# Kernel tuning notes

Measured on AMD Instinct MI355X. Metric: run time of the kernel, lower is better.

Reference implementation:

```python
import jax, jax.numpy as jnp
from jax import lax
import numpy as np

D_MODEL = 1024
BATCH = 8
SEQ = 2048
DEPTH = 2

N_GROUPS = 4
GROUP_HEADS = 4
GROUP_WIDTH = D_MODEL // N_GROUPS
HEAD_DIM = GROUP_WIDTH // GROUP_HEADS
MIX_WIDTH = N_GROUPS * GROUP_WIDTH
CONV_WIDTH = 3
RWKV_DECAY_RANK = 64
RWKV_ICLR_RANK = 64
RWKV_GATE_RANK = 128
RWKV_GN_EPS = 64e-5
RET_CHUNK = 128
MLA_Q_RANK = 384
MLA_KV_RANK = 128
MLA_NOPE = 64
MLA_ROPE = 32
MLA_V = 64
ATTN_BLOCK = 128
D_FF = 2816
ROPE_BASE = 10000.0
NORM_EPS = 1e-6
MAX_POS_OFFSET = 4096
IN_SPLITS = (
    GROUP_WIDTH, GROUP_WIDTH, GROUP_WIDTH,
    GROUP_WIDTH, GROUP_WIDTH, GROUP_WIDTH,
    RWKV_DECAY_RANK, RWKV_DECAY_RANK,
    RWKV_ICLR_RANK, RWKV_ICLR_RANK,
    RWKV_GATE_RANK,
    GROUP_WIDTH, GROUP_WIDTH, GROUP_WIDTH, GROUP_WIDTH,
    MLA_Q_RANK, MLA_KV_RANK + MLA_ROPE,
)
IN_WIDTH = sum(IN_SPLITS)


def rmsnorm(x, g):
    xf = x.astype(jnp.float32)
    y = xf * lax.rsqrt(jnp.mean(xf * xf, axis=-1, keepdims=True) + NORM_EPS)
    return (y * g.astype(jnp.float32)).astype(x.dtype)


def swiglu(x, w_gate, w_up, w_down):
    return (jax.nn.silu(x @ w_gate) * (x @ w_up)) @ w_down


def rope(x, pos):
    half = x.shape[-1] // 2
    inv = ROPE_BASE ** (-jnp.arange(half, dtype=jnp.float32) / half)
    ang = pos.astype(jnp.float32)[:, :, None, None] * inv
    cos, sin = jnp.cos(ang), jnp.sin(ang)
    xf = x.astype(jnp.float32)
    x1, x2 = xf[..., :half], xf[..., half:]
    return jnp.concatenate([x1 * cos - x2 * sin, x1 * sin + x2 * cos], axis=-1).astype(x.dtype)


def heads(t):
    b, s, _ = t.shape
    return t.reshape(b, s, GROUP_HEADS, HEAD_DIM).astype(jnp.float32)


def short_conv_mixer(x_in, b_gate, c_gate, conv_w):
    u = c_gate * x_in
    y = lax.conv_general_dilated(
        u, conv_w[:, None, :].astype(u.dtype), window_strides=(1,), padding=[(1, 1)],
        dimension_numbers=('NWC', 'WIO', 'NWC'), feature_group_count=GROUP_WIDTH)
    return b_gate * y


def rwkv7_scan(r, k, v, kk, a, decay, reverse):
    xs = tuple(jnp.moveaxis(t, 1, 0) for t in (r, k, v, kk, a, decay))
    b, _, h, n = r.shape

    def step(S, inp):
        r_t, k_t, v_t, kk_t, a_t, w_t = inp
        sa = jnp.einsum('bhvk,bhk->bhv', S, -kk_t)
        S = (S * w_t[:, :, None, :] + sa[..., None] * (kk_t * a_t)[:, :, None, :]
             + v_t[..., None] * k_t[:, :, None, :])
        return S, jnp.einsum('bhvk,bhk->bhv', S, r_t)

    S0 = jnp.zeros((b, h, n, n), jnp.float32)
    _, y = lax.scan(step, S0, xs, reverse=reverse)
    return jnp.moveaxis(y, 0, 1)


def rwkv7_mixer(r, k, v, wd_f, wd_b, ad_f, ad_b, gd, w0_f, w0_b, w2_f, w2_b,
                a0_f, a0_b, a2_f, a2_b, g2, k_k, k_a, r_k, lnx_g, lnx_b):
    b, s, _ = r.shape
    g = jax.nn.sigmoid(gd) @ g2
    kk = heads(k * k_k)
    kk = kk / jnp.maximum(jnp.sqrt(jnp.sum(kk * kk, axis=-1, keepdims=True)), 1e-12)
    rh, vh = heads(r), heads(v)
    y = jnp.zeros_like(rh)
    k_sum = jnp.zeros_like(rh)
    for wd, ad, w0, w2, a0, a2, rev in ((wd_f, ad_f, w0_f, w2_f, a0_f, a2_f, False),
                                        (wd_b, ad_b, w0_b, w2_b, a0_b, a2_b, True)):
        w_log = -jax.nn.softplus(-(w0 + jnp.tanh(wd) @ w2)) - 0.5
        decay = jnp.exp(-jnp.exp(w_log.astype(jnp.float32)))
        a = jax.nn.sigmoid(a0 + ad @ a2)
        k_dir = heads(k * (1.0 + (a - 1.0) * k_a))
        y = y + rwkv7_scan(rh, k_dir, vh, kk, heads(a), heads(decay), rev)
        k_sum = k_sum + k_dir
    mu = jnp.mean(y, axis=-1, keepdims=True)
    var = jnp.mean(jnp.square(y - mu), axis=-1, keepdims=True)
    yn = ((y - mu) * lax.rsqrt(var + RWKV_GN_EPS)).reshape(b, s, GROUP_WIDTH)
    yn = yn * lnx_g.astype(jnp.float32) + lnx_b.astype(jnp.float32)
    bonus = (jnp.sum(rh * k_sum * r_k.astype(jnp.float32), axis=-1, keepdims=True) * vh).reshape(b, s, GROUP_WIDTH)
    return (yn + bonus).astype(r.dtype) * g


def retention_mixer(q, k, v, g, pos, gn_g):
    b, s, _ = q.shape
    nc, C = s // RET_CHUNK, RET_CHUNK
    qh = rope(q.reshape(b, s, GROUP_HEADS, HEAD_DIM), pos)
    kh = rope(k.reshape(b, s, GROUP_HEADS, HEAD_DIM), pos) * (HEAD_DIM ** -0.5)
    vh = v.reshape(b, s, GROUP_HEADS, HEAD_DIM)
    chunk = lambda t: t.reshape(b, nc, C, GROUP_HEADS, HEAD_DIM).transpose(0, 3, 1, 2, 4).astype(jnp.float32)
    qc, kc, vc = chunk(qh), chunk(kh), chunk(vh)
    log_gamma = jnp.log(1.0 - 2.0 ** (-5.0 - jnp.arange(GROUP_HEADS, dtype=jnp.float32)))
    idx = jnp.arange(C, dtype=jnp.float32)
    intra_decay = jnp.exp(log_gamma[:, None, None] * jnp.abs(idx[:, None] - idx[None, :]))
    dec_start = jnp.exp(log_gamma[:, None] * idx)[None, :, None, :, None]
    dec_end = jnp.exp(log_gamma[:, None] * (C - idx))[None, :, None, :, None]
    chunk_decay = jnp.exp(log_gamma * C)[None, :, None, None]
    scores = jnp.einsum('bhnid,bhnjd->bhnij', qc, kc) * intra_decay[None, :, None]
    o = jnp.einsum('bhnij,bhnjd->bhnid', scores, vc)
    kv_f = jnp.einsum('bhnjd,bhnje->nbhde', kc * dec_end, vc)
    kv_b = jnp.einsum('bhnjd,bhnje->nbhde', kc * dec_start, vc)

    def step(R, summ):
        return R * chunk_decay + summ, R

    R0 = jnp.zeros((b, GROUP_HEADS, HEAD_DIM, HEAD_DIM), jnp.float32)
    _, R_f = lax.scan(step, R0, kv_f)
    _, R_b = lax.scan(step, R0, kv_b, reverse=True)
    o = (o + dec_start * jnp.einsum('bhnid,nbhde->bhnie', qc, R_f)
         + dec_end * jnp.einsum('bhnid,nbhde->bhnie', qc, R_b))
    o = o.transpose(0, 2, 3, 1, 4).reshape(b, s, GROUP_HEADS, HEAD_DIM)
    o = o * lax.rsqrt(jnp.mean(o * o, axis=-1, keepdims=True) + NORM_EPS)
    o = o.reshape(b, s, GROUP_WIDTH) * gn_g.astype(jnp.float32)
    return jax.nn.silu(g) * o.astype(q.dtype)


def mla_mixer(q_a, kv_a, pos, q_a_norm, q_b, kv_a_norm, kv_b):
    b, s, _ = q_a.shape
    q = (rmsnorm(q_a, q_a_norm) @ q_b).reshape(b, s, GROUP_HEADS, MLA_NOPE + MLA_ROPE)
    q_nope, q_rope = q[..., :MLA_NOPE], rope(q[..., MLA_NOPE:], pos)
    c_kv, k_rope = kv_a[..., :MLA_KV_RANK], kv_a[..., MLA_KV_RANK:]
    kv = (rmsnorm(c_kv, kv_a_norm) @ kv_b).reshape(b, s, GROUP_HEADS, MLA_NOPE + MLA_V)
    k_nope, v = kv[..., :MLA_NOPE], kv[..., MLA_NOPE:]
    k_rope = rope(k_rope[:, :, None, :], pos)[:, :, 0]
    scale = (MLA_NOPE + MLA_ROPE) ** -0.5
    nb = s // ATTN_BLOCK
    blocks = lambda t: t.reshape(b, nb, ATTN_BLOCK, GROUP_HEADS, t.shape[-1]).transpose(1, 0, 2, 3, 4)

    def attend(blk):
        qn, qr = blk
        sc = jnp.einsum('bqhd,bkhd->bhqk', qn, k_nope) + jnp.einsum('bqhr,bkr->bhqk', qr, k_rope)
        p = jax.nn.softmax(sc.astype(jnp.float32) * scale, axis=-1)
        return jnp.einsum('bhqk,bkhd->bqhd', p.astype(v.dtype), v)

    o = lax.map(attend, (blocks(q_nope), blocks(q_rope)))
    return o.transpose(1, 0, 2, 3, 4).reshape(b, s, GROUP_WIDTH)


def setup_inputs(seed: int = 0) -> dict:
    key = jax.random.key(seed)
    ks = iter(jax.random.split(key, 48))
    L, W, H, N = DEPTH, GROUP_WIDTH, GROUP_HEADS, HEAD_DIM
    f32 = jnp.float32

    def nrm(shape):
        return jax.random.normal(next(ks), shape, f32)

    def dense(shape, fan_in, scale=1.0):
        return nrm(shape) * (scale * fan_in ** -0.5)

    def gain(shape):
        return 1.0 + 0.02 * nrm(shape)

    decay_base = jnp.tile(jnp.linspace(-6.0, -1.0, N, dtype=f32), H)
    x = nrm((BATCH, SEQ, D_MODEL))
    offsets = jax.random.randint(next(ks), (BATCH, 1), 0, MAX_POS_OFFSET, dtype=jnp.int32)
    positions = offsets + jnp.arange(SEQ, dtype=jnp.int32)[None, :]
    return {
        'x': x,
        'positions': positions,
        'ffn1_norm': gain((L, D_MODEL)),
        'ffn1_w_gate': dense((L, D_MODEL, D_FF), D_MODEL),
        'ffn1_w_up': dense((L, D_MODEL, D_FF), D_MODEL),
        'ffn1_w_down': dense((L, D_FF, D_MODEL), D_FF),
        'mix_norm': gain((L, D_MODEL)),
        'w_in': dense((L, D_MODEL, IN_WIDTH), D_MODEL),
        'w_out': dense((L, MIX_WIDTH, D_MODEL), MIX_WIDTH),
        'conv_w': dense((L, CONV_WIDTH, W), CONV_WIDTH),
        'rwkv_w0_f': decay_base + 0.1 * nrm((L, W)),
        'rwkv_w0_b': decay_base + 0.1 * nrm((L, W)),
        'rwkv_w2_f': dense((L, RWKV_DECAY_RANK, W), RWKV_DECAY_RANK, 0.1),
        'rwkv_w2_b': dense((L, RWKV_DECAY_RANK, W), RWKV_DECAY_RANK, 0.1),
        'rwkv_a0_f': 0.1 * nrm((L, W)),
        'rwkv_a0_b': 0.1 * nrm((L, W)),
        'rwkv_a2_f': dense((L, RWKV_ICLR_RANK, W), RWKV_ICLR_RANK, 0.1),
        'rwkv_a2_b': dense((L, RWKV_ICLR_RANK, W), RWKV_ICLR_RANK, 0.1),
        'rwkv_g2': dense((L, RWKV_GATE_RANK, W), RWKV_GATE_RANK),
        'rwkv_k_k': 0.85 + 0.02 * nrm((L, W)),
        'rwkv_k_a': 1.0 + 0.02 * nrm((L, W)),
        'rwkv_r_k': 0.1 * nrm((L, H, N)),
        'rwkv_lnx_g': gain((L, W)),
        'rwkv_lnx_b': 0.01 * nrm((L, W)),
        'ret_gn_g': gain((L, W)),
        'mla_q_a_norm': gain((L, MLA_Q_RANK)),
        'mla_q_b': dense((L, MLA_Q_RANK, H * (MLA_NOPE + MLA_ROPE)), MLA_Q_RANK),
        'mla_kv_a_norm': gain((L, MLA_KV_RANK)),
        'mla_kv_b': dense((L, MLA_KV_RANK, H * (MLA_NOPE + MLA_V)), MLA_KV_RANK),
        'ffn2_norm': gain((L, D_MODEL)),
        'ffn2_w_gate': dense((L, D_MODEL, D_FF), D_MODEL),
        'ffn2_w_up': dense((L, D_MODEL, D_FF), D_MODEL),
        'ffn2_w_down': dense((L, D_FF, D_MODEL), D_FF),
        'final_norm': gain((D_MODEL,)),
    }


def reference(x, positions, ffn1_norm, ffn1_w_gate, ffn1_w_up, ffn1_w_down, mix_norm, w_in, w_out,
              conv_w, rwkv_w0_f, rwkv_w0_b, rwkv_w2_f, rwkv_w2_b, rwkv_a0_f, rwkv_a0_b, rwkv_a2_f,
              rwkv_a2_b, rwkv_g2, rwkv_k_k, rwkv_k_a, rwkv_r_k, rwkv_lnx_g, rwkv_lnx_b, ret_gn_g,
              mla_q_a_norm, mla_q_b, mla_kv_a_norm, mla_kv_b, ffn2_norm, ffn2_w_gate, ffn2_w_up,
              ffn2_w_down, final_norm):
# ... rest of the reference not shown
```

## Files before the change

kernel.hip:

```cpp
#include <hip/hip_runtime.h>
#include <hip/hip_cooperative_groups.h>
#include <cstdint>
#include <cstdio>
namespace cg = cooperative_groups;

#define LAS __attribute__((address_space(3)))
typedef unsigned short bf16_t;
typedef short bf16x8 __attribute__((ext_vector_type(8)));
typedef short s16x4 __attribute__((ext_vector_type(4)));
typedef float f32x4 __attribute__((ext_vector_type(4)));
typedef float f32x16 __attribute__((ext_vector_type(16)));
typedef float f32x2 __attribute__((ext_vector_type(2)));
typedef unsigned u32x4 __attribute__((ext_vector_type(4)));
typedef unsigned u32x2 __attribute__((ext_vector_type(2)));

constexpr int MTOK = 16384, SEQ = 2048, DM = 1024, FF = 2816, NU = 3584, INW = 3488;
constexpr float NEPS = 1e-6f;
constexpr int U_CX = 0, U_CB = 256, U_CC = 512, U_RK = 768, U_RR = 1024, U_RV = 1280, U_TQ = 1536, U_TG = 1792, U_TK = 2048,
              U_TV = 2304, U_QA = 2560, U_CKV = 2944, U_LORA = 3072, U_KR = 3456;
constexpr size_t MiB = 1u << 20;
constexpr size_t WS_SSQ = 0;
constexpr size_t WS_WGU1 = 1 * MiB, WS_WD1 = 12 * MiB, WS_WIN = 17 * MiB + 512 * 1024, WS_WLORA = 24 * MiB + 512 * 1024, WS_WMLA = 25 * MiB + 512 * 1024;
constexpr size_t WS_WOUT = 27 * MiB, WS_WGU2 = 29 * MiB, WS_WD2 = 40 * MiB;
constexpr size_t WS_XB = 46 * MiB;
constexpr size_t WS_YF = 46 * MiB, WS_YB = 54 * MiB, WS_AB = 62 * MiB, WS_GG = 70 * MiB;
constexpr size_t WS_U = 78 * MiB;
constexpr size_t WS_EF = 190 * MiB, WS_EB = 198 * MiB, WS_AF = 206 * MiB;
constexpr size_t WS_QM = 214 * MiB, WS_KN = 226 * MiB, WS_KR = 234 * MiB, WS_VTM = 235 * MiB, WS_VTR = 243 * MiB, WS_END = 255 * MiB;
constexpr size_t WS_SSQP = 251 * MiB, WS_SQQ = 253 * MiB, WS_SQKV = 254 * MiB;
constexpr int LDS_BYTES = 147456;

struct Args { const float* in[34]; float* out; unsigned char* ws; int ph_lo, ph_hi; };

__device__ __forceinline__ unsigned f2bf(float f) { unsigned u = __float_as_uint(f); return (u + 0x7fffu + ((u >> 16) & 1u)) >> 16; }
typedef __bf16 hwbf16x2 __attribute__((ext_vector_type(2)));
__device__ __forceinline__ unsigned pk2(float lo, float hi) { const f32x2 v = {lo, hi}; return __builtin_bit_cast(unsigned, __builtin_convertvector(v, hwbf16x2)); }
__device__ __forceinline__ float bflo(unsigned w) { return __uint_as_float(w << 16); }
__device__ __forceinline__ float bfhi(unsigned w) { return __uint_as_float(w & 0xffff0000u); }
__device__ __forceinline__ u32x4 pk8(const float* v) { u32x4 w; w.x = pk2(v[0], v[1]); w.y = pk2(v[2], v[3]); w.z = pk2(v[4], v[5]); w.w = pk2(v[6], v[7]); return w; }
__device__ __forceinline__ void unpk8(u32x4 w, float* v) { v[0] = bflo(w.x); v[1] = bfhi(w.x); v[2] = bflo(w.y); v[3] = bfhi(w.y); v[4] = bflo(w.z); v[5] = bfhi(w.z); v[6] = bflo(w.w); v[7] = bfhi(w.w); }
__device__ __forceinline__ float sigmoidf_(float x) { return __builtin_amdgcn_rcpf(1.0f + __expf(-x)); }
template <int CTRL> __device__ __forceinline__ float dppf(float x) { return __int_as_float(__builtin_amdgcn_update_dpp(0, __float_as_int(x), CTRL, 0xF, 0xF, true)); }
__device__ __forceinline__ float rowsum16(float x) { x += dppf<0xB1>(x); x += dppf<0x4E>(x); x += dppf<0x124>(x); x += dppf<0x128>(x); return x; }
__device__ __forceinline__ float wavesum(float v) { for (int o = 32; o > 0; o >>= 1) v += __shfl_xor(v, o); return v; }
__device__ __forceinline__ float sum16(const float* p) { const f32x4 a = *(const f32x4*)p, b = *(const f32x4*)(p + 4), c = *(const f32x4*)(p + 8), d = *(const f32x4*)(p + 12);
    return (((a[0] + a[1]) + (a[2] + a[3])) + ((b[0] + b[1]) + (b[2] + b[3]))) + (((c[0] + c[1]) + (c[2] + c[3])) + ((d[0] + d[1]) + (d[2] + d[3]))); }
__device__ __forceinline__ float sum12(const float* p) { const f32x4 a = *(const f32x4*)p, b = *(const f32x4*)(p + 4), c = *(const f32x4*)(p + 8);
    return (((a[0] + a[1]) + (a[2] + a[3])) + ((b[0] + b[1]) + (b[2] + b[3]))) + ((c[0] + c[1]) + (c[2] + c[3])); }
__device__ __forceinline__ float sum4(const float* p) { const f32x4 a = *(const f32x4*)p; return (a[0] + a[1]) + (a[2] + a[3]); }
__device__ __forceinline__ void rope_cs(int p, float inv, float& c, float& s) {
    const float ang = (float)p * inv; const float rev = ang * 0.15915494309189535f; const float fr = rev - floorf(rev);
    c = __builtin_amdgcn_cosf(fr); s = __builtin_amdgcn_sinf(fr);
}

namespace pg8 {
constexpr int BM = 256, BK = 64, HALF = 128, HTB = HALF * BK * 2, NXCD = 8, WGM = 8;
__host__ __device__ __forceinline__ int lds_byte(int r, int c) { const int st = (r >> 4) * 2 + (c >> 5), rr = r & 15, cc = c & 31, ob = rr * 64 + cc * 2; return st * 1024 + (ob ^ (((ob >> 9) & 1) << 5)); }
__host__ __device__ __forceinline__ void stage_rc(int b, int& R, int& C) { const int st = b / 1024, sb = b % 1024, swz = sb ^ (((sb >> 9) & 1) << 5); R = (st >> 1) * 16 + swz / 64; C = (st & 1) * 32 + (swz % 64) / 2; }
__host__ __device__ __forceinline__ int perm32(int rho) { const int n = rho >> 4, i = rho & 15; return 8 * (i >> 2) + 4 * n + (i & 3); }
struct Unit { int pm, pn; };
struct Gemm { const bf16_t* A; const bf16_t* Bt; int M, N, K, lda, kseg; };
struct StaticOrder {
    int nM, nN, nwg, G, c;
    __device__ void init(int M, int N, int G_, int c_) { nM = M / BM; nN = N / BM; nwg = nM * nN; G = G_; c = c_; }
    __device__ bool next(int i, Unit& u) const {
        const long L = (long)i * G + c; if (L >= nwg) return false;
        int wgid = (int)L; { const int q = nwg / NXCD, r = nwg % NXCD, xcd = wgid % NXCD, off = wgid / NXCD; wgid = (xcd < r ? xcd * (q + 1) : r * (q + 1) + (xcd - r) * q) + off; }
        const int nig = WGM * nN, gid = wgid / nig, fm = gid * WGM, gsz = (nM - fm) < WGM ? (nM - fm) : WGM;
        u.pm = fm + ((wgid % nig) % gsz); u.pn = (wgid % nig) / gsz; return true;
    }
};
template <class Epi, class Sched>
__device__ __forceinline__ void gemm_phase(LAS unsigned char* lds, const Gemm g, const Sched& S, const Epi& E, const int tid) {
    const int wid = __builtin_amdgcn_readfirstlane(tid >> 6), lane = tid & 63, wr = wid >> 2, wc = wid & 3, fr = lane & 15, fq = lane >> 4;
    const int K = g.K, nt = K / BK;
    unsigned voffA[2], voffB[2];
#pragma unroll
    for (int i = 0; i < 2; ++i) { int R, C; stage_rc(tid * 16 + i * 8192, R, C); const int Rb = (R & ~31) + perm32(R & 31);
        voffA[i] = (unsigned)(R * g.lda + C) * 2u; voffB[i] = (unsigned)(Rb * K + C) * 2u; }
    const size_t kstep = (size_t)(BK * 2);
    const size_t hstepA = (size_t)HALF * g.lda * 2, tstepA = 2 * hstepA;
    const size_t hstepB = (size_t)HALF * K * 2, tstepB = 2 * hstepB;
    const size_t kseg = (size_t)g.kseg;
    const unsigned ldsw = (unsigned)wid * 1024u;
    const int aoff = lds_byte(wr * 64 + fr, fq * 8), boff = lds_byte(wc * 32 + fr, fq * 8);
#define KOFFA(t) ((size_t)((t) >> 2) * kseg + (size_t)((t) & 3) * kstep)
#define PG8_SA(b, h) (((b) * 2 + (h)) * HTB)
#define PG8_SB(b, h) ((4 + (b) * 2 + (h)) * HTB)
#define PG8_STAGE(bufoff, gbase, voff) do { _Pragma("unroll") for (int _i = 0; _i < 2; ++_i) { unsigned _vo = (voff)[_i]; asm volatile("" : "+v"(_vo)); \
        __builtin_amdgcn_global_load_lds((const unsigned*)((const char*)(gbase) + _vo), (LAS unsigned*)(lds + (bufoff) + ldsw + _i * 8192), 16, 0, 0); } } while (0)
#define PG8_LDA(dst, b, h) do { _Pragma("unroll") for (int m = 0; m < 4; ++m) _Pragma("unroll") for (int k = 0; k < 2; ++k) dst[m][k] = *(const LAS bf16x8*)(lds + PG8_SA(b, h) + aoff + m * 2048 + k * 1024); } while (0)
#define PG8_LDB(dst, b, h) do { _Pragma("unroll") for (int n = 0; n < 2; ++n) _Pragma("unroll") for (int k = 0; k < 2; ++k) dst[n][k] = *(const LAS bf16x8*)(lds + PG8_SB(b, h) + boff + n * 2048 + k * 1024); } while (0)
#define PG8_MMA(ai, bj, At, Bt) do { __builtin_amdgcn_s_setprio(1); _Pragma("unroll") for (int m = 0; m < 4; ++m) _Pragma("unroll") for (int n = 0; n < 2; ++n) _Pragma("unroll") for (int k = 0; k < 2; ++k) \
        acc[ai][bj][m][n] = __builtin_amdgcn_mfma_f32_16x16x32_bf16(Bt[n][k], At[m][k], acc[ai][bj][m][n], 0, 0, 0); __builtin_amdgcn_s_setprio(0); } while (0)
#define PG8_WAIT_V(n) asm volatile("s_waitcnt vmcnt(" #n ")" ::: "memory")
#define PG8_WAIT_L(n) asm volatile("s_waitcnt lgkmcnt(" #n ")" ::: "memory")
#define PG8_BAR __builtin_amdgcn_s_barrier()
#define PG8_SCHED __builtin_amdgcn_sched_barrier(0)
    Unit cur, nxt; int ui = 0;
    if (!S.next(0, cur)) return;
    f32x4 acc[2][2][4][2];
#pragma unroll
// ... 12 lines not shown
    PG8_STAGE(PG8_SB(1, 0), cB + kstep, voffB); PG8_STAGE(PG8_SA(1, 0), cA + KOFFA(1), voffA); PG8_STAGE(PG8_SB(1, 1), cB + hstepB + kstep, voffB);
    PG8_WAIT_V(6); PG8_BAR;
    for (;;) {
        const bool has_next = S.next(ui + 1, nxt);
        const char* nA = has_next ? (const char*)g.A + (size_t)nxt.pm * tstepA : cA; const char* nB = has_next ? (const char*)g.Bt + (size_t)nxt.pn * tstepB : cB;
#pragma unroll 1
        for (int t = 0; t < nt; t += 2) {
            const bool last = (t == nt - 2);
            const char* a1 = cA + KOFFA(t + 1);
            const char* a2 = last ? nA : cA + KOFFA(t + 2); const char* b2 = last ? nB : cB + (size_t)(t + 2) * kstep;
            const char* a3 = last ? nA + KOFFA(1) : cA + KOFFA(t + 3); const char* b3 = b2 + kstep;
            PG8_LDB(B0, 0, 0); PG8_LDB(B1, 0, 1); PG8_SCHED; PG8_LDA(At, 0, 0); PG8_STAGE(PG8_SA(1, 1), a1 + hstepA, voffA);
            PG8_WAIT_V(8); PG8_WAIT_L(0); PG8_BAR; PG8_MMA(0, 0, At, B0); PG8_MMA(0, 1, At, B1); PG8_BAR; PG8_SCHED;
            PG8_LDA(At, 0, 1); PG8_STAGE(PG8_SB(0, 0), b2, voffB); PG8_STAGE(PG8_SB(0, 1), b2 + hstepB, voffB); PG8_STAGE(PG8_SA(0, 0), a2, voffA);
            PG8_WAIT_V(8); PG8_WAIT_L(0); PG8_BAR; PG8_MMA(1, 0, At, B0); PG8_MMA(1, 1, At, B1); PG8_BAR; PG8_SCHED;
            PG8_LDB(B0, 1, 0); PG8_LDB(B1, 1, 1); PG8_SCHED; PG8_LDA(At, 1, 0); PG8_STAGE(PG8_SA(0, 1), a2 + hstepA, voffA);
            PG8_WAIT_V(8); PG8_WAIT_L(0); PG8_BAR; PG8_MMA(0, 0, At, B0); PG8_MMA(0, 1, At, B1); PG8_BAR; PG8_SCHED;
            PG8_LDA(At, 1, 1); PG8_STAGE(PG8_SB(1, 0), b3, voffB); PG8_STAGE(PG8_SB(1, 1), b3 + hstepB, voffB); PG8_STAGE(PG8_SA(1, 0), a3, voffA);
            PG8_WAIT_V(8); PG8_WAIT_L(0); PG8_BAR; PG8_MMA(1, 0, At, B0); PG8_MMA(1, 1, At, B1); PG8_BAR; PG8_SCHED;
        }
        if (wr == 0) PG8_BAR;
        E(acc, cur, wr, wc, fr, fq);
        if (!has_next) break;
#pragma unroll
        for (int a = 0; a < 2; ++a)
#pragma unroll
            for (int b = 0; b < 2; ++b)
#pragma unroll
                for (int m = 0; m < 4; ++m)
#pragma unroll
                    for (int n = 0; n < 2; ++n) acc[a][b][m][n] = (f32x4){0.f, 0.f, 0.f, 0.f};
        cur = nxt; cA = nA; cB = nB; ++ui;
        if (wr == 1) PG8_BAR;
    }
    PG8_WAIT_V(0);
    PG8_BAR;
#undef KOFFA
#undef PG8_SA
#undef PG8_SB
#undef PG8_STAGE
#undef PG8_LDA
#undef PG8_LDB
#undef PG8_MMA
#undef PG8_WAIT_V
#undef PG8_WAIT_L
#undef PG8_BAR
#undef PG8_SCHED
}
typedef f32x4 Acc[2][2][4][2];

struct EpiGU {
    const float* ssq; bf16_t* H;
    __device__ __forceinline__ void operator()(const Acc& acc, const Unit& u, int wr, int wc, int fr, int fq) const {
#pragma unroll
        for (int ai = 0; ai < 2; ++ai)
#pragma unroll
            for (int m = 0; m < 4; ++m) {
                const int row = u.pm * BM + ai * HALF + wr * 64 + m * 16 + fr;
                const float rs = rsqrtf(sum16(ssq + (size_t)row * 16) * (1.0f / DM) + NEPS);
                float hv[8];
#pragma unroll
                for (int n = 0; n < 2; ++n)
#pragma unroll
                    for (int j = 0; j < 4; ++j) { const float gv = acc[ai][0][m][n][j] * rs, uv = acc[ai][1][m][n][j] * rs; hv[4 * n + j] = gv * sigmoidf_(gv) * uv; }
                *(u32x4*)(H + (size_t)row * FF + u.pn * HALF + wc * 32 + fq * 8) = pk8(hv);
            }
    }
};
struct EpiRes {
    const float* xin; float* xout; bf16_t* xb; float* ssq_next; float alpha; int dry;
    __device__ __forceinline__ void operator()(const Acc& acc, const Unit& u, int wr, int wc, int fr, int fq) const {
#pragma unroll
        for (int ai = 0; ai < 2; ++ai)
#pragma unroll
            for (int m = 0; m < 4; ++m) {
                const int row = u.pm * BM + ai * HALF + wr * 64 + m * 16 + fr;
                float sq = 0.f;
#pragma unroll
                for (int bj = 0; bj < 2; ++bj) {
                    const size_t off = (size_t)row * DM + u.pn * BM + bj * HALF + wc * 32 + fq * 8;
                    f32x4 x0 = *(const f32x4*)(xin + off), x1 = *(const f32x4*)(xin + off + 4);
                    x0 += alpha * acc[ai][bj][m][0]; x1 += alpha * acc[ai][bj][m][1];
                    if (dry <= 0) { *(f32x4*)(xout + off) = x0; *(f32x4*)(xout + off + 4) = x1; }
                    float v[8] = {x0[0], x0[1], x0[2], x0[3], x1[0], x1[1], x1[2], x1[3]};
                    if (dry >= 0) *(u32x4*)(xb + off) = pk8(v);
#pragma unroll
                    for (int j = 0; j < 8; ++j) sq += v[j] * v[j];
                }
                sq += __shfl_xor(sq, 16); sq += __shfl_xor(sq, 32);
                if (fq == 0) ssq_next[(size_t)row * 16 + u.pn * 4 + wc] = sq;
            }
    }
};
struct EpiWin {
    const float* ssq; const int* pos; bf16_t* U; float* ssq_q; float* ssq_kv; bf16_t* KR; bf16_t* VTR;
    __device__ __forceinline__ void operator()(const Acc& acc, const Unit& u, int wr, int wc, int fr, int fq) const {
#pragma unroll
        for (int bj = 0; bj < 2; ++bj) {
            const int hf = 2 * u.pn + bj;
            int mode = 0;
            if (hf == 12 || hf == 13 || hf == 16 || hf == 17) mode = 1; else if (hf == 18 || hf == 19) mode = 2; else if (hf >= 20 && hf <= 22) mode = 3;
            else if (hf == 23) mode = 4; else if (hf == 24) mode = 5; else if (hf == 26) mode = 6; else if (hf == 27) mode = 7;
            float inv[4];
#pragma unroll
            for (int q = 0; q < 4; ++q) { const int n = q >> 1, pp = q & 1;
                inv[q] = (mode == 7) ? exp2f(-(float)(4 * fq + 2 * n + pp) * (13.287712379549449f / 16.0f)) : exp2f(-(float)(16 * (wc & 1) + 4 * fq + 2 * n + pp) * (13.287712379549449f / 32.0f)); }
#pragma unroll
            for (int ai = 0; ai < 2; ++ai)
#pragma unroll
                for (int m = 0; m < 4; ++m) {
                    const int row = u.pm * BM + ai * HALF + wr * 64 + m * 16 + fr;
                    const float rs = rsqrtf(sum16(ssq + (size_t)row * 16) * (1.0f / DM) + NEPS);
                    float v[8];
#pragma unroll
                    for (int n = 0; n < 2; ++n)
#pragma unroll
                        for (int j = 0; j < 4; ++j) v[4 * n + j] = acc[ai][bj][m][n][j] * rs;
                    if (mode == 1 || mode == 7) {
                        const int p = pos[row];
#pragma unroll
                        for (int q = 0; q < 4; ++q) { float c, s; rope_cs(p, inv[q], c, s); const float x1 = v[2 * q], x2 = v[2 * q + 1]; v[2 * q] = x1 * c - x2 * s; v[2 * q + 1] = x1 * s + x2 * c; }
                    } else if (mode == 5) {
#pragma unroll
                        for (int j = 0; j < 8; ++j) { const float e = __expf(2.0f * v[j]); v[j] = 1.0f - 2.0f * __builtin_amdgcn_rcpf(e + 1.0f); }
                    } else if (mode == 6) {
#pragma unroll
                        for (int j = 0; j < 8; ++j) v[j] = sigmoidf_(v[j]);
                    }
                    if (mode == 2) {
                        const int b = row >> 11, t = row & 2047, h = 2 * (hf - 18) + (wc >> 1), dv0 = 32 * (wc & 1) + 8 * fq;
                        bf16_t* vt = VTR + ((size_t)((b * 4 + h) * 64 + dv0)) * SEQ + t;
#pragma unroll
                        for (int j = 0; j < 8; ++j) vt[(size_t)j * SEQ] = (bf16_t)f2bf(v[j]);
                    } else if (mode == 7) {
                        if (wc == 0) *(u32x4*)(KR + (size_t)row * 32 + fq * 8) = pk8(v);
                    } else {
                        *(u32x4*)(U + (size_t)row * NU + hf * HALF + wc * 32 + fq * 8) = pk8(v);
                        if (mode == 3 || mode == 4) {
                            float sq = 0.f;
#pragma unroll
                            for (int j = 0; j < 8; ++j) sq += v[j] * v[j];
                            sq += __shfl_xor(sq, 16); sq += __shfl_xor(sq, 32);
                            if (fq == 0) { if (mode == 3) ssq_q[(size_t)row * 16 + (hf - 20) * 4 + wc] = sq; else ssq_kv[(size_t)row * 4 + wc] = sq; }
                        }
                    }
                    __builtin_amdgcn_sched_barrier(0);
                }
        }
    }
};
struct EpiLora {
    unsigned char* ws; const float* b0; const float* b1; const float* b2; const float* b3;
    __device__ __forceinline__ void operator()(const Acc& acc, const Unit& u, int wr, int wc, int fr, int fq) const {
        const int comp = u.pn;
        bf16_t* D = (bf16_t*)(ws + (comp < 3 ? WS_EF + (size_t)comp * 8 * MiB : WS_AB + (size_t)(comp - 3) * 8 * MiB));
        const float* B = comp == 0 ? b0 : comp == 1 ? b1 : comp == 2 ? b2 : b3;
        const float c0 = comp < 2 ? 0.6065306597126334f : 1.0f;
        const bool act = comp < 4;
#pragma unroll
        for (int bj = 0; bj < 2; ++bj) {
            const int ch = bj * HALF + wc * 32 + fq * 8;
            f32x4 bb0 = {0.f, 0.f, 0.f, 0.f}, bb1 = {0.f, 0.f, 0.f, 0.f};
            if (act) { bb0 = *(const f32x4*)(B + ch); bb1 = *(const f32x4*)(B + ch + 4); }
#pragma unroll
            for (int ai = 0; ai < 2; ++ai)
#pragma unroll
                for (int m = 0; m < 4; ++m) {
                    const int row = u.pm * BM + ai * HALF + wr * 64 + m * 16 + fr;
                    const f32x4 x0 = acc[ai][bj][m][0] + bb0, x1 = acc[ai][bj][m][1] + bb1;
                    float v[8] = {x0[0], x0[1], x0[2], x0[3], x1[0], x1[1], x1[2], x1[3]};
                    if (act) {
#pragma unroll
                        for (int j = 0; j < 8; ++j) v[j] = c0 * sigmoidf_(v[j]);
                    }
                    *(u32x4*)(D + (size_t)row * 256 + ch) = pk8(v);
                }
        }
    }
};
struct EpiMla {
    const float* ssq_q; const float* ssq_kv; const int* pos; bf16_t* QM; bf16_t* KN; bf16_t* VTM;
    __device__ __forceinline__ void operator()(const Acc& acc, const Unit& u, int wr, int wc, int fr, int fq) const {
        float inv[4];
#pragma unroll
        for (int q = 0; q < 4; ++q) inv[q] = exp2f(-(float)(4 * fq + q) * (13.287712379549449f / 16.0f));
#pragma unroll
        for (int bj = 0; bj < 2; ++bj) {
            const int n0 = u.pn * BM + bj * HALF + wc * 32;
            if (n0 >= 896) continue;
            const bool isq = n0 < 384;
            const bool isrope = isq && ((n0 >> 5) % 3 == 2);
            const int nn = n0 - 384, hh = nn >> 7, c0 = nn & 127;
#pragma unroll
            for (int ai = 0; ai < 2; ++ai)
#pragma unroll
                for (int m = 0; m < 4; ++m) {
                    const int row = u.pm * BM + ai * HALF + wr * 64 + m * 16 + fr;
                    const float rs = isq ? rsqrtf(sum12(ssq_q + (size_t)row * 16) * (1.0f / 384.0f) + NEPS) : rsqrtf(sum4(ssq_kv + (size_t)row * 4) * (1.0f / 128.0f) + NEPS);
                    float v[8];
#pragma unroll
                    for (int n = 0; n < 2; ++n)
#pragma unroll
                        for (int j = 0; j < 4; ++j) v[4 * n + j] = acc[ai][bj][m][n][j] * rs;
                    if (isq) {
                        if (isrope) { const int p = pos[row];
#pragma unroll
                            for (int q = 0; q < 4; ++q) { float c, s; rope_cs(p, inv[q], c, s); const float x1 = v[2 * q], x2 = v[2 * q + 1]; v[2 * q] = x1 * c - x2 * s; v[2 * q + 1] = x1 * s + x2 * c; } }
                        *(u32x4*)(QM + (size_t)row * 384 + n0 + fq * 8) = pk8(v);
                    } else if (c0 < 64) {
                        *(u32x4*)(KN + (size_t)row * 256 + hh * 64 + c0 + fq * 8) = pk8(v);
                    } else {
                        const int b = row >> 11, t = row & 2047, dv0 = c0 - 64 + 8 * fq;
                        bf16_t* vt = VTM + ((size_t)((b * 4 + hh) * 64 + dv0)) * SEQ + t;
#pragma unroll
                        for (int j = 0; j < 8; ++j) vt[(size_t)j * SEQ] = (bf16_t)f2bf(v[j]);
                    }
                    __builtin_amdgcn_sched_barrier(0);
                }
        }
    }
};
}

template <int MODE>
__device__ __forceinline__ void attn_unit(LAS unsigned char* lds, unsigned char* ws, const float* gn_g, int unit, const int tid, const int ocol = U_TG) {
    constexpr int DQK = MODE == 0 ? 96 : 64, NS = DQK / 16, KS = (DQK + 8) * 2, VS = 136, KBUF = 64 * KS, VBUF = 64 * VS, CPR = DQK / 8, NKC = 64 * CPR;
    const int wid = tid >> 6, lane = tid & 63, ql = lane & 31, hi = lane >> 5;
    const int b = unit >> 5, h = (unit >> 3) & 3, qb = unit & 7;
    const int tok0 = b * SEQ, qi = qb * 256 + wid * 32 + ql;
    bf16_t* U = (bf16_t*)(ws + WS_U);
    const bf16_t* QM = (const bf16_t*)(ws + WS_QM); const bf16_t* KN = (const bf16_t*)(ws + WS_KN); const bf16_t* KR = (const bf16_t*)(ws + WS_KR);
    const bf16_t* VT = (const bf16_t*)(ws + (MODE == 0 ? WS_VTM : WS_VTR)) + (size_t)((b * 4 + h) * 64) * SEQ;
    bf16x8 qf[NS];
    { const bf16_t* qrow = MODE == 0 ? QM + (size_t)(tok0 + qi) * 384 + h * 96 : U + (size_t)(tok0 + qi) * NU + U_TQ + h * 64;
#pragma unroll
      for (int s = 0; s < NS; ++s) qf[s] = *(const bf16x8*)(qrow + 16 * s + 8 * hi); }
    const int kc0 = tid, kc1 = tid + 512;
    const int vdv = tid >> 3, vcc = tid & 7;
    u32x4 kreg0, kreg1 = {0, 0, 0, 0}, vreg;
    auto kaddr = [&](int c, int j0) -> const bf16_t* {
        const int key = c / CPR, cc = c % CPR; const size_t tok = (size_t)(tok0 + j0 + key);
        if (MODE == 0) return cc < 8 ? KN + tok * 256 + h * 64 + cc * 8 : KR + tok * 32 + (cc - 8) * 8;
        return U + tok * NU + U_TK + h * 64 + cc * 8;
    };
    auto gload = [&](int j0) {
        kreg0 = *(const u32x4*)kaddr(kc0, j0);
        if (kc1 < NKC) kreg1 = *(const u32x4*)kaddr(kc1, j0);
        vreg = *(const u32x4*)(VT + (size_t)vdv * SEQ + j0 + vcc * 8);
    };
    auto lwrite = [&](int buf) {
        LAS unsigned char* kb = lds + buf * KBUF; LAS unsigned char* vb = lds + 2 * KBUF + buf * VBUF;
        *(LAS u32x4*)(kb + (kc0 / CPR) * KS + (kc0 % CPR) * 16) = kreg0;
        if (kc1 < NKC) *(LAS u32x4*)(kb + (kc1 / CPR) * KS + (kc1 % CPR) * 16) = kreg1;
        *(LAS u32x2*)(vb + vdv * VS + vcc * 16) = (u32x2){vreg.x, vreg.y};
        *(LAS u32x2*)(vb + vdv * VS + vcc * 16 + 8) = (u32x2){vreg.z, vreg.w};
    };
    f32x16 ot[2];
#pragma unroll
    for (int i = 0; i < 16; ++i) { ot[0][i] = 0.f; ot[1][i] = 0.f; }
    float mrun = -1e30f, lrun = 0.f;
    const float lgam = MODE == 1 ? log2f(1.0f - exp2f(-5.0f - (float)h)) : 0.f;
    __syncthreads();
    gload(0); lwrite(0);
    __syncthreads();
    constexpr int NT = SEQ / 64;
    for (int t = 0; t < NT; ++t) {
        const int buf = t & 1;
        if (t + 1 < NT) gload((t + 1) * 64);
        LAS unsigned char* kb = lds + buf * KBUF; LAS unsigned char* vb = lds + 2 * KBUF + buf * VBUF;
        f32x16 st[2];
// ... 369 lines not shown
        ((volatile LAS unsigned*)(lds + PTAB_OFF + 512))[0] = 0u; ((volatile LAS unsigned*)(lds + PTAB_OFF + 512))[1] = 0u;
    }
    __syncthreads();
    { const XcdBarrier xb0 = xcd_barrier_post((unsigned*)a.ws, (volatile LAS unsigned*)(lds + PTAB_OFF + 512)); if (threadIdx.x == 0) ((volatile LAS unsigned*)(lds + PTAB_OFF + 512))[2] = xb0.x; }
    __syncthreads();
    const int ph_lo = a.ph_lo, ph_hi = a.ph_hi;
#define INP(i) ((const float*)ldptr(ptab, (i)))

    for (int ph = ph_lo; ph < ph_hi; ++ph) {
        unsigned char* ws = (unsigned char*)ldptr(ptab, 35);
        float* const outp = (float*)ldptr(ptab, 34);
        const int* pos = (const int*)INP(1);
        int tid = threadIdx.x; asm volatile("" : "+v"(tid));
        const int wid = tid >> 6, lane = tid & 63;
        const long gtid = (long)bid * 512 + tid, gth = (long)nb * 512;
        float* ssq = (float*)(ws + WS_SSQP);
        float* sqq = (float*)(ws + WS_SQQ); float* sqkv = (float*)(ws + WS_SQKV);
#define SSQI(i) (ssq + (size_t)((i) & 1) * MTOK * 16)
        bf16_t* XB = (bf16_t*)(ws + WS_XB); bf16_t* U = (bf16_t*)(ws + WS_U);
        if (PHON(0) && ph == 0) {
          for (int rep = 0; rep < NREP(0); ++rep) {
            for (int row = bid * 8 + wid; row < MTOK; row += nb * 8) {
                const float* xr = INP(0) + (size_t)row * DM; float sq = 0.f;
#pragma unroll
                for (int i = 0; i < 2; ++i) {
                    const int c = i * 512 + lane * 8;
                    const f32x4 x0 = *(const f32x4*)(xr + c), x1 = *(const f32x4*)(xr + c + 4);
                    float v[8] = {x0[0], x0[1], x0[2], x0[3], x1[0], x1[1], x1[2], x1[3]};
#pragma unroll
                    for (int j = 0; j < 8; ++j) sq += v[j] * v[j];
                    *(u32x4*)(XB + (size_t)row * DM + c) = pk8(v);
                }
                sq = wavesum(sq);
                if (lane == 0) { float* sp = ssq + (size_t)row * 16; *(f32x4*)sp = (f32x4){sq, 0.f, 0.f, 0.f}; *(f32x4*)(sp + 4) = (f32x4){0.f, 0.f, 0.f, 0.f}; *(f32x4*)(sp + 8) = (f32x4){0.f, 0.f, 0.f, 0.f}; *(f32x4*)(sp + 12) = (f32x4){0.f, 0.f, 0.f, 0.f}; }
            }
            convert_region_a(ptab, 0, gtid, gth);
            if (nb < 256) convert_region_b(ptab, 0, gtid, gth);
          }
        } else if (PHON(1) && ph == 19) {
            const float* fg = INP(33);
            for (int row = bid * 8 + wid; row < MTOK; row += nb * 8) {
                float* xr = outp + (size_t)row * DM;
                f32x4 xv[4]; float sq = 0.f;
#pragma unroll
                for (int i = 0; i < 4; ++i) { xv[i] = *(const f32x4*)(xr + i * 256 + lane * 4); sq += xv[i][0] * xv[i][0] + xv[i][1] * xv[i][1] + xv[i][2] * xv[i][2] + xv[i][3] * xv[i][3]; }
                sq = wavesum(sq);
                const float rs = rsqrtf(sq * (1.0f / DM) + NEPS);
#pragma unroll
                for (int i = 0; i < 4; ++i) { const int c = i * 256 + lane * 4; const f32x4 g = *(const f32x4*)(fg + c); *(f32x4*)(xr + c) = xv[i] * rs * g; }
            }
        } else {
            const int l = (ph - 1) / 9, k = (ph - 1) % 9;
            pg8::StaticOrder S;
            auto do_conv = [&](long cg0, long cgt) {
                const float* cw = INP(9) + l * 768;
                for (long it = cg0; it < (long)MTOK * 32; it += cgt) {
                    const int tok = (int)(it >> 5), c8 = (int)(it & 31) * 8, t = tok & (SEQ - 1);
                    float acc8[8] = {0.f, 0.f, 0.f, 0.f, 0.f, 0.f, 0.f, 0.f};
#pragma unroll
                    for (int j = 0; j < 3; ++j) {
                        const int tt = t + j - 1;
                        if (tt >= 0 && tt < SEQ) {
                            const bf16_t* ur = U + (size_t)(tok + j - 1) * NU;
                            float cx[8], cc[8]; unpk8(*(const u32x4*)(ur + U_CX + c8), cx); unpk8(*(const u32x4*)(ur + U_CC + c8), cc);
#pragma unroll
                            for (int i = 0; i < 8; ++i) acc8[i] += cw[j * 256 + c8 + i] * (cx[i] * cc[i]);
                        }
                    }
                    bf16_t* bp = U + (size_t)tok * NU + U_CB + c8; float cb[8]; unpk8(*(const u32x4*)bp, cb);
#pragma unroll
                    for (int i = 0; i < 8; ++i) acc8[i] *= cb[i];
                    *(u32x4*)bp = pk8(acc8);
                }
            };
            if (PHON(2) && (k == 0 || k == 7)) {
                const int f2 = (k == 7);
                pg8::Gemm g{XB, (const bf16_t*)(ws + (f2 ? WS_WGU2 : WS_WGU1)), MTOK, 2 * FF, DM, DM, 512};
                pg8::EpiGU E{SSQI(3 * l + (f2 ? 2 : 0)), U};
                S.init(MTOK, 2 * FF, nb, bid);
                for (int rep = 0; rep < NREP(1); ++rep) pg8::gemm_phase(lds, g, S, E, tid);
            } else if (PHON(3) && (k == 1 || k == 8 || k == 6)) {
                pg8::Gemm g; pg8::EpiRes E;
                if (k == 6) { g = pg8::Gemm{U + U_CB, (const bf16_t*)(ws + WS_WOUT), MTOK, DM, DM, NU, 768 * 2}; E = pg8::EpiRes{outp, outp, XB, SSQI(3 * l + 2), 1.0f, 0}; }
                else { const int f2 = (k == 8);
                    g = pg8::Gemm{U, (const bf16_t*)(ws + (f2 ? WS_WD2 : WS_WD1)), MTOK, DM, FF, FF, 512};
                    E = pg8::EpiRes{(l == 0 && !f2) ? INP(0) : outp, outp, XB, SSQI(3 * l + (f2 ? 3 : 1)), 0.5f, 0}; }
                S.init(MTOK, DM, nb, bid);
                { const int nr = (k == 6) ? NREP(9) : NREP(8); for (int rep = 0; rep < nr; ++rep) { E.dry = (rep + 1 < nr) ? 1 : ((k == 8 && l == 1) ? -1 : 0); pg8::gemm_phase(lds, g, S, E, tid); } }
            } else if (PHON(4) && k == 2) {
                pg8::Gemm g{XB, (const bf16_t*)(ws + WS_WIN), MTOK, NU, DM, DM, 512};
                pg8::EpiWin E{SSQI(3 * l + 1), pos, U, sqq, sqkv, (bf16_t*)(ws + WS_KR), (bf16_t*)(ws + WS_VTR)};
                S.init(MTOK, NU, nb, bid);
                for (int rep = 0; rep < NREP(2); ++rep) pg8::gemm_phase(lds, g, S, E, tid);
            } else if (PHON(5) && k == 3) {
                if (PHON(8)) {   pg8::Gemm g{U + U_LORA, (const bf16_t*)(ws + WS_WLORA), MTOK, 1280, 384, NU, 512};
                    pg8::EpiLora E{ws, INP(10) + l * 256, INP(11) + l * 256, INP(14) + l * 256, INP(15) + l * 256};
                    S.init(MTOK, 1280, nb, bid);
                    for (int rep = 0; rep < NREP(3); ++rep) pg8::gemm_phase(lds, g, S, E, tid); }
                if (PHON(9)) {   pg8::Gemm g{U + U_QA, (const bf16_t*)(ws + WS_WMLA), MTOK, 1024, 512, NU, 512};
                    pg8::EpiMla E{sqq, sqkv, pos, (bf16_t*)(ws + WS_QM), (bf16_t*)(ws + WS_KN), (bf16_t*)(ws + WS_VTM)};
                    S.init(MTOK, 1024, nb, bid);
                    for (int rep = 0; rep < NREP(3); ++rep) pg8::gemm_phase(lds, g, S, E, tid); }
                if (PHON(10) && nb < 256) do_conv(gtid, gth);
            } else if (PHON(6) && k == 4) {
                if (nb >= 256 && bid >= 128) do_conv((long)(bid - 128) * 512 + tid, (long)128 * 512);
                for (int rep = 0; rep < NREP(4); ++rep) for (int sx = bid; sx < 128; sx += nb) rwkv_scan(lds, ws, INP(19) + l * 256, INP(20) + l * 256, sx, tid);
                for (int rep = 0; rep < NREP(5); ++rep) {
                    unsigned* ctr = (unsigned*)ws + 3600 + l + 2 * rep;
                    volatile LAS unsigned* uw = (volatile LAS unsigned*)(lds + PTAB_OFF + 640);
                    const float* gng = INP(24) + l * 256;
                    const int ocol = (rep + 1 < NREP(5)) ? U_TV : U_TG;
                    for (;;) {
                        __syncthreads();
                        if (tid == 0) *uw = atomicAdd(ctr, 1u);
                        __syncthreads();
                        const int unit = __builtin_amdgcn_readfirstlane(*uw);
                        if (unit >= 512) break;
                        if (unit < 256) attn_unit<0>(lds, ws, nullptr, unit, tid); else attn_unit<1>(lds, ws, gng, unit - 256, tid, ocol);
                    }
                }
                if (nb >= 256 && bid >= 128) {
                    const long g2 = (long)(bid - 128) * 512 + tid, gt2 = (long)128 * 512;
                    if (l == 0) { convert_region_b(ptab, 0, g2, gt2); convert_region_a(ptab, 1, g2, gt2); } else convert_region_b(ptab, 1, g2, gt2);
                } else if (nb < 256) { if (l == 0) convert_region_a(ptab, 1, gtid, gth); else convert_region_b(ptab, 1, gtid, gth); }
            } else if (PHON(7) && k == 5) {
                const bf16_t* YF = (const bf16_t*)(ws + WS_YF); const bf16_t* YB = (const bf16_t*)(ws + WS_YB);
                const bf16_t* AF = (const bf16_t*)(ws + WS_AF); const bf16_t* AB = (const bf16_t*)(ws + WS_AB); const bf16_t* GG = (const bf16_t*)(ws + WS_GG);
                const float* k_a = INP(20) + l * 256; const float* r_k = INP(21) + l * 256; const float* lg = INP(22) + l * 256; const float* lb = INP(23) + l * 256;
                for (int rep = 0; rep < NREP(7); ++rep)
                for (int gidx = bid * 32 + (tid >> 4); gidx < MTOK * 4; gidx += nb * 32) {
                    const int tok = gidx >> 2, h = gidx & 3, ch = h * 64 + 4 * (tid & 15);
                    const size_t lr = (size_t)tok * 256 + ch; bf16_t* ur = U + (size_t)tok * NU;
                    const u32x2 wf = *(const u32x2*)(YF + lr), wb = *(const u32x2*)(YB + lr);
                    f32x4 y = {bflo(wf.x) + bflo(wb.x), bfhi(wf.x) + bfhi(wb.x), bflo(wf.y) + bflo(wb.y), bfhi(wf.y) + bfhi(wb.y)};
                    const float mu = rowsum16(y[0] + y[1] + y[2] + y[3]) * (1.0f / 64.0f);
                    const f32x4 d = y - mu;
                    const float var = rowsum16(d[0] * d[0] + d[1] * d[1] + d[2] * d[2] + d[3] * d[3]) * (1.0f / 64.0f);
                    const float rsd = rsqrtf(var + 64e-5f);
                    const u32x2 wr_ = *(const u32x2*)(ur + U_RR + ch), wk_ = *(const u32x2*)(ur + U_RK + ch), wv_ = *(const u32x2*)(ur + U_RV + ch);
                    const u32x2 waf = *(const u32x2*)(AF + lr), wab = *(const u32x2*)(AB + lr), wg_ = *(const u32x2*)(GG + lr);
                    const f32x4 r4 = {bflo(wr_.x), bfhi(wr_.x), bflo(wr_.y), bfhi(wr_.y)}, k4 = {bflo(wk_.x), bfhi(wk_.x), bflo(wk_.y), bfhi(wk_.y)}, v4 = {bflo(wv_.x), bfhi(wv_.x), bflo(wv_.y), bfhi(wv_.y)};
                    const f32x4 af = {bflo(waf.x), bfhi(waf.x), bflo(waf.y), bfhi(waf.y)}, ab = {bflo(wab.x), bfhi(wab.x), bflo(wab.y), bfhi(wab.y)}, g4 = {bflo(wg_.x), bfhi(wg_.x), bflo(wg_.y), bfhi(wg_.y)};
                    const f32x4 ka = *(const f32x4*)(k_a + ch), rk = *(const f32x4*)(r_k + ch), lg4 = *(const f32x4*)(lg + ch), lb4 = *(const f32x4*)(lb + ch);
                    const f32x4 ksum = k4 * (2.0f + (af + ab - 2.0f) * ka);
                    const f32x4 pr = r4 * ksum * rk;
                    const float bs = rowsum16(pr[0] + pr[1] + pr[2] + pr[3]);
                    const f32x4 o = (d * rsd * lg4 + lb4 + bs * v4) * g4;
                    u32x2 w; w.x = pk2(o[0], o[1]); w.y = pk2(o[2], o[3]);
                    *(u32x2*)(ur + (rep + 1 < NREP(7) ? U_TV : U_RR) + ch) = w;
                }

            }
        }
        if (ph + 1 < ph_hi) {
            if (ph_hi > 1000) grid.sync();
            { XcdBarrier xb; xb.st = (volatile LAS unsigned*)(lds + PTAB_OFF + 512); xb.bar = (unsigned*)ldptr(ptab, 35); xb.x = __builtin_amdgcn_readfirstlane(xb.st[2]); xcd_barrier(xb); if (NREP(10) > 1) { xcd_barrier(xb); xcd_barrier(xb); } }
        }
    }
// ... 35 lines not shown
```

Measured before the change: 2.438 ms.

## Hoist row-norm loads in GEMM epilogues and move conv out of scan phase

The GEMM epilogues now preload the per-row sum-of-squares partials and positions for all eight rows up front, with each lane reading a quarter and combining via cross-lane shuffles. This replaces repeated sixteen-wide loads per row, and the sched_barrier calls are removed so the compiler can interleave work more freely. The short-convolution mixer is also moved out of the RWKV scan phase, where it used otherwise idle blocks, into the LoRA/MLA phase on all blocks. That changes cross-phase load balance and may lengthen the GEMM phase.

```diff
diff --git a/kernel.hip b/kernel.hip
--- a/kernel.hip
+++ b/kernel.hip
@@ -48,6 +48,7 @@
 __device__ __forceinline__ float sum12(const float* p) { const f32x4 a = *(const f32x4*)p, b = *(const f32x4*)(p + 4), c = *(const f32x4*)(p + 8);
     return (((a[0] + a[1]) + (a[2] + a[3])) + ((b[0] + b[1]) + (b[2] + b[3]))) + ((c[0] + c[1]) + (c[2] + c[3])); }
 __device__ __forceinline__ float sum4(const float* p) { const f32x4 a = *(const f32x4*)p; return (a[0] + a[1]) + (a[2] + a[3]); }
+__device__ __forceinline__ float xfq(float v) { v += __shfl_xor(v, 16); v += __shfl_xor(v, 32); return v; }
 __device__ __forceinline__ void rope_cs(int p, float inv, float& c, float& s) {
     const float ang = (float)p * inv; const float rev = ang * 0.15915494309189535f; const float fr = rev - floorf(rev);
     c = __builtin_amdgcn_cosf(fr); s = __builtin_amdgcn_sinf(fr);
@@ -166,12 +167,17 @@
 struct EpiGU {
     const float* ssq; bf16_t* H;
     __device__ __forceinline__ void operator()(const Acc& acc, const Unit& u, int wr, int wc, int fr, int fq) const {
+        float rsv[8];
+#pragma unroll
+        for (int r8 = 0; r8 < 8; ++r8) { const int row = u.pm * BM + (r8 >> 2) * HALF + wr * 64 + (r8 & 3) * 16 + fr; rsv[r8] = sum4(ssq + (size_t)row * 16 + fq * 4); }
+#pragma unroll
+        for (int r8 = 0; r8 < 8; ++r8) rsv[r8] = rsqrtf(xfq(rsv[r8]) * (1.0f / DM) + NEPS);
 #pragma unroll
         for (int ai = 0; ai < 2; ++ai)
 #pragma unroll
             for (int m = 0; m < 4; ++m) {
                 const int row = u.pm * BM + ai * HALF + wr * 64 + m * 16 + fr;
-                const float rs = rsqrtf(sum16(ssq + (size_t)row * 16) * (1.0f / DM) + NEPS);
+                const float rs = rsv[ai * 4 + m];
                 float hv[8];
 #pragma unroll
                 for (int n = 0; n < 2; ++n)
@@ -209,6 +215,11 @@
 struct EpiWin {
     const float* ssq; const int* pos; bf16_t* U; float* ssq_q; float* ssq_kv; bf16_t* KR; bf16_t* VTR;
     __device__ __forceinline__ void operator()(const Acc& acc, const Unit& u, int wr, int wc, int fr, int fq) const {
+        float rsv[8]; int posv[8];
+#pragma unroll
+        for (int r8 = 0; r8 < 8; ++r8) { const int row = u.pm * BM + (r8 >> 2) * HALF + wr * 64 + (r8 & 3) * 16 + fr; rsv[r8] = sum4(ssq + (size_t)row * 16 + fq * 4); posv[r8] = pos[row]; }
+#pragma unroll
+        for (int r8 = 0; r8 < 8; ++r8) rsv[r8] = rsqrtf(xfq(rsv[r8]) * (1.0f / DM) + NEPS);
 #pragma unroll
         for (int bj = 0; bj < 2; ++bj) {
             const int hf = 2 * u.pn + bj;
@@ -224,14 +235,14 @@
 #pragma unroll
                 for (int m = 0; m < 4; ++m) {
                     const int row = u.pm * BM + ai * HALF + wr * 64 + m * 16 + fr;
-                    const float rs = rsqrtf(sum16(ssq + (size_t)row * 16) * (1.0f / DM) + NEPS);
+                    const float rs = rsv[ai * 4 + m];
                     float v[8];
 #pragma unroll
                     for (int n = 0; n < 2; ++n)
 #pragma unroll
                         for (int j = 0; j < 4; ++j) v[4 * n + j] = acc[ai][bj][m][n][j] * rs;
                     if (mode == 1 || mode == 7) {
-                        const int p = pos[row];
+                        const int p = posv[ai * 4 + m];
 #pragma unroll
                         for (int q = 0; q < 4; ++q) { float c, s; rope_cs(p, inv[q], c, s); const float x1 = v[2 * q], x2 = v[2 * q + 1]; v[2 * q] = x1 * c - x2 * s; v[2 * q + 1] = x1 * s + x2 * c; }
                     } else if (mode == 5) {
@@ -258,7 +269,6 @@
                             if (fq == 0) { if (mode == 3) ssq_q[(size_t)row * 16 + (hf - 20) * 4 + wc] = sq; else ssq_kv[(size_t)row * 4 + wc] = sq; }
                         }
                     }
-                    __builtin_amdgcn_sched_barrier(0);
                 }
         }
     }
@@ -298,6 +308,11 @@
         float inv[4];
 #pragma unroll
         for (int q = 0; q < 4; ++q) inv[q] = exp2f(-(float)(4 * fq + q) * (13.287712379549449f / 16.0f));
+        float rsq[8], rskv[8]; int posv[8];
+#pragma unroll
+        for (int r8 = 0; r8 < 8; ++r8) { const int row = u.pm * BM + (r8 >> 2) * HALF + wr * 64 + (r8 & 3) * 16 + fr; rsq[r8] = fq < 3 ? sum4(ssq_q + (size_t)row * 16 + fq * 4) : 0.f; rskv[r8] = ssq_kv[(size_t)row * 4 + fq]; posv[r8] = pos[row]; }
+#pragma unroll
+        for (int r8 = 0; r8 < 8; ++r8) { rsq[r8] = rsqrtf(xfq(rsq[r8]) * (1.0f / 384.0f) + NEPS); rskv[r8] = rsqrtf(xfq(rskv[r8]) * (1.0f / 128.0f) + NEPS); }
 #pragma unroll
         for (int bj = 0; bj < 2; ++bj) {
             const int n0 = u.pn * BM + bj * HALF + wc * 32;
@@ -310,14 +325,14 @@
 #pragma unroll
                 for (int m = 0; m < 4; ++m) {
                     const int row = u.pm * BM + ai * HALF + wr * 64 + m * 16 + fr;
-                    const float rs = isq ? rsqrtf(sum12(ssq_q + (size_t)row * 16) * (1.0f / 384.0f) + NEPS) : rsqrtf(sum4(ssq_kv + (size_t)row * 4) * (1.0f / 128.0f) + NEPS);
+                    const float rs = isq ? rsq[ai * 4 + m] : rskv[ai * 4 + m];
                     float v[8];
 #pragma unroll
                     for (int n = 0; n < 2; ++n)
 #pragma unroll
                         for (int j = 0; j < 4; ++j) v[4 * n + j] = acc[ai][bj][m][n][j] * rs;
                     if (isq) {
-                        if (isrope) { const int p = pos[row];
+                        if (isrope) { const int p = posv[ai * 4 + m];
 #pragma unroll
                             for (int q = 0; q < 4; ++q) { float c, s; rope_cs(p, inv[q], c, s); const float x1 = v[2 * q], x2 = v[2 * q + 1]; v[2 * q] = x1 * c - x2 * s; v[2 * q + 1] = x1 * s + x2 * c; } }
                         *(u32x4*)(QM + (size_t)row * 384 + n0 + fq * 8) = pk8(v);
@@ -329,7 +344,6 @@
 #pragma unroll
                         for (int j = 0; j < 8; ++j) vt[(size_t)j * SEQ] = (bf16_t)f2bf(v[j]);
                     }
-                    __builtin_amdgcn_sched_barrier(0);
                 }
         }
     }
@@ -805,27 +819,6 @@
         } else {
             const int l = (ph - 1) / 9, k = (ph - 1) % 9;
             pg8::StaticOrder S;
-            auto do_conv = [&](long cg0, long cgt) {
-                const float* cw = INP(9) + l * 768;
-                for (long it = cg0; it < (long)MTOK * 32; it += cgt) {
-                    const int tok = (int)(it >> 5), c8 = (int)(it & 31) * 8, t = tok & (SEQ - 1);
-                    float acc8[8] = {0.f, 0.f, 0.f, 0.f, 0.f, 0.f, 0.f, 0.f};
-#pragma unroll
-                    for (int j = 0; j < 3; ++j) {
-                        const int tt = t + j - 1;
-                        if (tt >= 0 && tt < SEQ) {
-                            const bf16_t* ur = U + (size_t)(tok + j - 1) * NU;
-                            float cx[8], cc[8]; unpk8(*(const u32x4*)(ur + U_CX + c8), cx); unpk8(*(const u32x4*)(ur + U_CC + c8), cc);
-#pragma unroll
-                            for (int i = 0; i < 8; ++i) acc8[i] += cw[j * 256 + c8 + i] * (cx[i] * cc[i]);
-                        }
-                    }
-                    bf16_t* bp = U + (size_t)tok * NU + U_CB + c8; float cb[8]; unpk8(*(const u32x4*)bp, cb);
-#pragma unroll
-                    for (int i = 0; i < 8; ++i) acc8[i] *= cb[i];
-                    *(u32x4*)bp = pk8(acc8);
-                }
-            };
             if (PHON(2) && (k == 0 || k == 7)) {
                 const int f2 = (k == 7);
                 pg8::Gemm g{XB, (const bf16_t*)(ws + (f2 ? WS_WGU2 : WS_WGU1)), MTOK, 2 * FF, DM, DM, 512};
@@ -854,9 +847,29 @@
                     pg8::EpiMla E{sqq, sqkv, pos, (bf16_t*)(ws + WS_QM), (bf16_t*)(ws + WS_KN), (bf16_t*)(ws + WS_VTM)};
                     S.init(MTOK, 1024, nb, bid);
                     for (int rep = 0; rep < NREP(3); ++rep) pg8::gemm_phase(lds, g, S, E, tid); }
-                if (PHON(10) && nb < 256) do_conv(gtid, gth);
+                if (PHON(10)) {
+                    const float* cw = INP(9) + l * 768;
+                    for (int rep = 0; rep < NREP(6); ++rep)
+                    for (long it = gtid; it < (long)MTOK * 32; it += gth) {
+                        const int tok = (int)(it >> 5), c8 = (int)(it & 31) * 8, t = tok & (SEQ - 1);
+                        float acc8[8] = {0.f, 0.f, 0.f, 0.f, 0.f, 0.f, 0.f, 0.f};
+#pragma unroll
+                        for (int j = 0; j < 3; ++j) {
+                            const int tt = t + j - 1;
+                            if (tt >= 0 && tt < SEQ) {
+                                const bf16_t* ur = U + (size_t)(tok + j - 1) * NU;
+                                float cx[8], cc[8]; unpk8(*(const u32x4*)(ur + U_CX + c8), cx); unpk8(*(const u32x4*)(ur + U_CC + c8), cc);
+#pragma unroll
+                                for (int i = 0; i < 8; ++i) acc8[i] += cw[j * 256 + c8 + i] * (cx[i] * cc[i]);
+                            }
+                        }
+                        bf16_t* bp = U + (size_t)tok * NU + U_CB + c8; float cb[8]; unpk8(*(const u32x4*)bp, cb);
+#pragma unroll
+                        for (int i = 0; i < 8; ++i) acc8[i] *= cb[i];
+                        *(u32x4*)(rep + 1 < NREP(6) ? U + (size_t)tok * NU + U_TV + c8 : bp) = pk8(acc8);
+                    }
+                }
             } else if (PHON(6) && k == 4) {
-                if (nb >= 256 && bid >= 128) do_conv((long)(bid - 128) * 512 + tid, (long)128 * 512);
                 for (int rep = 0; rep < NREP(4); ++rep) for (int sx = bid; sx < 128; sx += nb) rwkv_scan(lds, ws, INP(19) + l * 256, INP(20) + l * 256, sx, tid);
                 for (int rep = 0; rep < NREP(5); ++rep) {
                     unsigned* ctr = (unsigned*)ws + 3600 + l + 2 * rep;
```

After: 2.383 ms (median of 2 runs). -2.2%, faster.
